# Performance work log

Measured on AMD Instinct MI355X. Metric: run time of the kernel, lower is better.

The kernel has to match this reference:

```python
import jax, jax.numpy as jnp
from jax import lax
import numpy as np

D_MODEL = 1024
BATCH = 1
SEQ = 16384
DEPTH = 4

HEAD_DIM = 64
ROPE_THETA = 10000.0
LN_EPS = 1e-5
NEG_INF = -1e30
Q_BLOCK = 128

NSA_HEADS = 8
NSA_GROUPS = 2
NSA_HPG = NSA_HEADS // NSA_GROUPS
NSA_Q_W = NSA_HEADS * HEAD_DIM
NSA_KV_W = NSA_GROUPS * HEAD_DIM
CMP_LEN = 32
CMP_STRIDE = 16
CMP_HIDDEN = 128
SLC_BLOCK = 64
SLC_RATIO = SLC_BLOCK // CMP_STRIDE
SLC_TOPK = 16
NSA_WINDOW = 512
FORCE_SCORE = 1e6

DIL_PAIRS = ((128, 1), (512, 4), (2048, 16))
DIL_HPG = 4
DIL_HEADS = DIL_HPG * 3
DIL_W = DIL_HEADS * HEAD_DIM
DIL_OUT_W = DIL_HPG * HEAD_DIM

SGU_CHUNK = 128
SGU_GROUPS = 4
SGU_GROUP_CH = 128
SGU_WIDTH = SGU_GROUPS * SGU_GROUP_CH

FFN_DIM = 2816

N_BRANCH = 3
IN_COLS = NSA_Q_W + 6 * NSA_KV_W + N_BRANCH * NSA_HEADS + 3 * DIL_W + 2 * SGU_WIDTH + N_BRANCH * D_MODEL

DEEPNORM_ALPHA = (2 * DEPTH) ** 0.25
DEEPNORM_BETA = (8 * DEPTH) ** -0.25


def layer_norm(x, g, b):
    xf = x.astype(jnp.float32)
    mu = jnp.mean(xf, axis=-1, keepdims=True)
    var = jnp.mean(jnp.square(xf - mu), axis=-1, keepdims=True)
    return ((xf - mu) * lax.rsqrt(var + LN_EPS) * g + b).astype(x.dtype)


def swiglu(x, w_gate, w_up, w_down):
    return (jax.nn.silu(x @ w_gate) * (x @ w_up)) @ w_down


def rope_tables(seq):
    inv = 1.0 / (ROPE_THETA ** (jnp.arange(0, HEAD_DIM, 2, dtype=jnp.float32) / HEAD_DIM))
    ang = jnp.arange(seq, dtype=jnp.float32)[:, None] * inv[None, :]
    return jnp.cos(ang), jnp.sin(ang)


def apply_rope(x, cos, sin):
    half = HEAD_DIM // 2
    shape = (1, x.shape[1]) + (1,) * (x.ndim - 3) + (half,)
    c = cos.reshape(shape).astype(x.dtype)
    s = sin.reshape(shape).astype(x.dtype)
    x1, x2 = x[..., :half], x[..., half:]
    return jnp.concatenate([x1 * c - x2 * s, x2 * c + x1 * s], axis=-1)


def masked_softmax(scores, mask):
    s = jnp.where(mask, scores.astype(jnp.float32), NEG_INF)
    m = jnp.max(s, axis=-1, keepdims=True)
    e = jnp.exp(s - m) * mask
    den = jnp.sum(e, axis=-1, keepdims=True)
    p = e / jnp.maximum(den, 1e-30)
    lse = m[..., 0] + jnp.log(jnp.maximum(den[..., 0], 1e-30))
    return p, lse


def compress_blocks(x, pos, w1, w2):
    B, S, G, Dh = x.shape
    n_cmp = S // CMP_STRIDE
    xp = jnp.pad(x, ((0, 0), (0, CMP_STRIDE), (0, 0), (0, 0)))
    sub = xp.reshape(B, n_cmp + 1, CMP_STRIDE, G, Dh)
    blk = jnp.concatenate([sub[:, :-1], sub[:, 1:]], axis=2) + pos[None, None, :, None, :]
    flat = blk.transpose(0, 1, 3, 2, 4).reshape(B, n_cmp, G, CMP_LEN * Dh)
    return jax.nn.gelu(flat @ w1) @ w2


def nsa_mixer(q, k_c, v_c, k_s, v_s, k_w, v_w, gate, pk_pos, pk_w1, pk_w2, pv_pos, pv_w1, pv_w2, cos, sin):
    B, S = q.shape[:2]
    G, HPG, Dh = NSA_GROUPS, NSA_HPG, HEAD_DIM
    scale = Dh ** -0.5
    n_cmp = S // CMP_STRIDE
    n_slc = S // SLC_BLOCK
    n_blk = S // Q_BLOCK
    top_k = min(SLC_TOPK, n_slc)
    q = q.reshape(B, S, G, HPG, Dh)
    q_rot = apply_rope(q, cos, sin)
    k_s = apply_rope(k_s, cos, sin)
    k_w = apply_rope(k_w, cos, sin)
    kc = compress_blocks(k_c, pk_pos, pk_w1, pk_w2)
    vc = compress_blocks(v_c, pv_pos, pv_w1, pv_w2)
    c_end = jnp.arange(n_cmp) * CMP_STRIDE + (CMP_LEN - 1)
    ks_b = k_s.reshape(B, n_slc, SLC_BLOCK, G, Dh).transpose(0, 3, 1, 2, 4)
    vs_b = v_s.reshape(B, n_slc, SLC_BLOCK, G, Dh).transpose(0, 3, 1, 2, 4)
    kw_p = jnp.pad(k_w, ((0, 0), (NSA_WINDOW, 0), (0, 0), (0, 0)))
    vw_p = jnp.pad(v_w, ((0, 0), (NSA_WINDOW, 0), (0, 0), (0, 0)))
    slc_idx = jnp.arange(n_slc)
    bi = jnp.arange(B)[:, None, None, None]
    gi = jnp.arange(G)[None, :, None, None]

    def block_fn(args):
        blk, qr, qp = args
        t = blk * Q_BLOCK + jnp.arange(Q_BLOCK)
        s_c = jnp.einsum('bqghd,bngd->bghqn', qr, kc) * scale
        p_c, _ = masked_softmax(s_c, c_end[None, :] <= t[:, None])
        o_c = jnp.einsum('bghqn,bngd->bqghd', p_c.astype(vc.dtype), vc)
        imp = jnp.pad(jnp.sum(p_c, axis=2), ((0, 0), (0, 0), (0, 0), (1, SLC_RATIO - 1)))
        p_slc = imp[..., :n_cmp].reshape(B, G, Q_BLOCK, n_slc, SLC_RATIO).sum(-1) + imp[..., SLC_RATIO::SLC_RATIO]
        cur = (t // SLC_BLOCK)[:, None]
        forced = (slc_idx[None] == 0) | (slc_idx[None] == cur) | (slc_idx[None] == cur - 1)
        future = slc_idx[None] * SLC_BLOCK > t[:, None]
        sel_score = jnp.where(forced, FORCE_SCORE, jnp.where(future, -1.0, p_slc))
        _, idx = lax.top_k(sel_score, top_k)
        kg = ks_b[bi, gi, idx].reshape(B, G, Q_BLOCK, top_k * SLC_BLOCK, Dh)
        vg = vs_b[bi, gi, idx].reshape(B, G, Q_BLOCK, top_k * SLC_BLOCK, Dh)
        kpos = (idx[..., None] * SLC_BLOCK + jnp.arange(SLC_BLOCK)).reshape(B, G, Q_BLOCK, top_k * SLC_BLOCK)
        s_s = jnp.einsum('bqghd,bgqkd->bghqk', qp, kg) * scale
        p_s, _ = masked_softmax(s_s, (kpos <= t[None, None, :, None])[:, :, None])
        o_s = jnp.einsum('bghqk,bgqkd->bqghd', p_s.astype(vg.dtype), vg)
        kw = lax.dynamic_slice_in_dim(kw_p, blk * Q_BLOCK, Q_BLOCK + NSA_WINDOW, axis=1)
        vw = lax.dynamic_slice_in_dim(vw_p, blk * Q_BLOCK, Q_BLOCK + NSA_WINDOW, axis=1)
        kpos_w = blk * Q_BLOCK - NSA_WINDOW + jnp.arange(Q_BLOCK + NSA_WINDOW)
        diff = t[:, None] - kpos_w[None, :]
        m_w = (diff >= 0) & (diff < NSA_WINDOW) & (kpos_w[None, :] >= 0)
        s_w = jnp.einsum('bqghd,bkgd->bghqk', qp, kw) * scale
        p_w, _ = masked_softmax(s_w, m_w)
        o_w = jnp.einsum('bghqk,bkgd->bqghd', p_w.astype(vw.dtype), vw)
        return o_c, o_s, o_w

    def to_blocks(x):
        return jnp.moveaxis(x.reshape(B, n_blk, Q_BLOCK, G, HPG, Dh), 1, 0)

    o_c, o_s, o_w = lax.map(block_fn, (jnp.arange(n_blk), to_blocks(q), to_blocks(q_rot)))
    back = lambda o: jnp.moveaxis(o, 0, 1).reshape(B, S, G, HPG, Dh)
    g = jax.nn.sigmoid(gate.reshape(B, S, G, HPG, N_BRANCH))[..., None]
    o = g[..., 0, :] * back(o_c) + g[..., 1, :] * back(o_s) + g[..., 2, :] * back(o_w)
    return o.reshape(B, S, NSA_Q_W)


def dilated_group(q, k, v, span, dil):
    B, S, Hg, Dh = q.shape
    unit = dil * Q_BLOCK
    s_pad = -(-S // unit) * unit
    m_len = s_pad // dil
    n_sub = m_len // Q_BLOCK

    def to_sub(x):
        x = jnp.pad(x, ((0, 0), (0, s_pad - S), (0, 0), (0, 0)))
        x = x.reshape(B, m_len, dil, Hg, Dh).transpose(0, 2, 1, 3, 4)
        return x.reshape(B, dil, n_sub, Q_BLOCK, Hg, Dh)

    def with_prev(x):
        prev = jnp.pad(x, ((0, 0), (0, 0), (1, 0), (0, 0), (0, 0), (0, 0)))[:, :, :-1]
        return jnp.concatenate([prev, x], axis=3)

    qs = to_sub(q)
    ks = with_prev(to_sub(k))
    vs = with_prev(to_sub(v))
    scores = jnp.einsum('brnqhd,brnkhd->brnhqk', qs, ks) * (Dh ** -0.5)
    qi = jnp.arange(Q_BLOCK)[:, None] + Q_BLOCK
    ki = jnp.arange(2 * Q_BLOCK)[None, :]
    delta = qi - ki
    band = (delta >= 0) & (delta <= span)
    first = (jnp.arange(n_sub) == 0)[:, None, None] & (ki < Q_BLOCK)[None]
    mask = (band[None] & ~first)[:, None]
    p, lse = masked_softmax(scores, mask)
    o = jnp.einsum('brnhqk,brnkhd->brnqhd', p.astype(vs.dtype), vs)
    o = o.reshape(B, dil, m_len, Hg, Dh).transpose(0, 2, 1, 3, 4).reshape(B, s_pad, Hg, Dh)[:, :S]
    lse = lse.transpose(0, 1, 2, 4, 3).reshape(B, dil, m_len, Hg).transpose(0, 2, 1, 3).reshape(B, s_pad, Hg)[:, :S]
    return o, lse


def dilated_mixer(q, k, v, cos, sin):
    B, S = q.shape[:2]
    q = apply_rope(q.reshape(B, S, DIL_HEADS, HEAD_DIM), cos, sin)
    k = apply_rope(k.reshape(B, S, DIL_HEADS, HEAD_DIM), cos, sin)
    v = v.reshape(B, S, DIL_HEADS, HEAD_DIM)
    outs, lses = [], []
    for gidx, (win, dil) in enumerate(DIL_PAIRS):
        hs = slice(gidx * DIL_HPG, (gidx + 1) * DIL_HPG)
        o, lse = dilated_group(q[:, :, hs], k[:, :, hs], v[:, :, hs], win // dil, dil)
        outs.append(o)
        lses.append(lse)
    w = jax.nn.softmax(jnp.stack(lses, axis=0), axis=0)
    o = jnp.sum(w[..., None].astype(v.dtype) * jnp.stack(outs, axis=0), axis=0)
    return o.reshape(B, S, DIL_OUT_W)


def sgu_mixer(uv, ln_g, ln_b, w_s, b_s):
    B, S, _ = uv.shape
    uv = jax.nn.gelu(uv)
    u, v = uv[..., :SGU_WIDTH], uv[..., SGU_WIDTH:]
    v = layer_norm(v, ln_g, ln_b)
    vc = v.reshape(B, S // SGU_CHUNK, SGU_CHUNK, SGU_GROUPS, SGU_GROUP_CH)
    causal = jnp.tril(jnp.ones((SGU_CHUNK, SGU_CHUNK), dtype=bool))
    ws = jnp.where(causal[None], w_s, 0)
    sv = jnp.einsum('gts,bnsgc->bntgc', ws, vc) + b_s.T[None, None, :, :, None]
    return u * sv.reshape(B, S, SGU_WIDTH)


def token_mixing(h, w_in, pk_pos, pk_w1, pk_w2, pv_pos, pv_w1, pv_w2, sgu_ln_g, sgu_ln_b, sgu_w, sgu_b,
                 w_branch_a, w_branch_b, w_branch_c, w_out, cos, sin):
    sizes = [NSA_Q_W] + [NSA_KV_W] * 6 + [N_BRANCH * NSA_HEADS, DIL_W, DIL_W, DIL_W, 2 * SGU_WIDTH, N_BRANCH * D_MODEL]
    z = h @ w_in
    parts = jnp.split(z, np.cumsum(sizes)[:-1].tolist(), axis=-1)
    q_a, kc, vc, ks, vs, kw, vw, g_a, q_b, k_b, v_b, uv, g_m = parts
    B, S, _ = h.shape
    kv = lambda t: t.reshape(B, S, NSA_GROUPS, HEAD_DIM)
    y_a = nsa_mixer(q_a, kv(kc), kv(vc), kv(ks), kv(vs), kv(kw), kv(vw), g_a,
                    pk_pos, pk_w1, pk_w2, pv_pos, pv_w1, pv_w2, cos, sin) @ w_branch_a
    y_b = dilated_mixer(q_b, k_b, v_b, cos, sin) @ w_branch_b
    y_c = sgu_mixer(uv, sgu_ln_g, sgu_ln_b, sgu_w, sgu_b) @ w_branch_c
# ... rest of the reference not shown
```

## Files before the change

### kernel.hip

```cpp
#include <hip/hip_runtime.h>
#include <hip/hip_cooperative_groups.h>
#include <cstdio>
#include <cstdint>
#include <cmath>
namespace cg = cooperative_groups;
namespace pg8 {
#define PG8_LAS __attribute__((address_space(3)))
typedef unsigned short bf16_t;
typedef short bf16x8 __attribute__((ext_vector_type(8)));
typedef float f32x4 __attribute__((ext_vector_type(4)));
typedef unsigned u32x4 __attribute__((ext_vector_type(4)));
constexpr int BM = 256, BK = 64, HALF = 128, HTB = HALF * BK * 2  , STAGE_BYTES = 8 * HTB, NXCD = 8, WGM = 8;

__host__ __device__ __forceinline__ int lds_byte(int r, int c) { const int st = (r >> 4) * 2 + (c >> 5), rr = r & 15, cc = c & 31, ob = rr * 64 + cc * 2; return st * 1024 + (ob ^ (((ob >> 9) & 1) << 5)); }
__host__ __device__ __forceinline__ void stage_rc(int b, int& R, int& C) { const int st = b / 1024, sb = b % 1024, swz = sb ^ (((sb >> 9) & 1) << 5); R = (st >> 1) * 16 + swz / 64; C = (st & 1) * 32 + (swz % 64) / 2; }
__host__ __device__ __forceinline__ int perm32(int rho) { const int n = rho >> 4, i = rho & 15; return 8 * (i >> 2) + 4 * n + (i & 3); }

struct Unit { int pm, pn; };
struct Gemm { const bf16_t* A; const bf16_t* Bt; int M, N, K; };

struct StaticOrder {
    int nM, nN, nwg, G, c;
    __host__ __device__ void init(int M, int N, int G_, int c_) { nM = M / BM; nN = N / BM; nwg = nM * nN; G = G_; c = c_; }
    __host__ __device__ bool next(int i, Unit& u) const {
// ... 615 lines not shown
        const float l0 = LSE[(size_t)t * 4 + hi], l1 = LSE[((size_t)S + t) * 4 + hi], l2 = LSE[((size_t)2 * S + t) * 4 + hi];
        const float mx = fmaxf(l0, fmaxf(l1, l2));
        float w0 = fexp2(l0 - mx), w1 = fexp2(l1 - mx), w2 = fexp2(l2 - mx); const float iw = 1.0f / (w0 + w1 + w2); w0 *= iw; w1 *= iw; w2 *= iw;
        const size_t off = (size_t)t * 256 + hi * 64 + ch * 8;
        const u32x4 a = *(const u32x4*)(OD + off), b = *(const u32x4*)(OD + (size_t)S * 256 + off), c = *(const u32x4*)(OD + (size_t)2 * S * 256 + off);
        u32x4 w;
        w.x = pk2(w0 * bflo(a.x) + w1 * bflo(b.x) + w2 * bflo(c.x), w0 * bfhi(a.x) + w1 * bfhi(b.x) + w2 * bfhi(c.x));
        w.y = pk2(w0 * bflo(a.y) + w1 * bflo(b.y) + w2 * bflo(c.y), w0 * bfhi(a.y) + w1 * bfhi(b.y) + w2 * bfhi(c.y));
        w.z = pk2(w0 * bflo(a.z) + w1 * bflo(b.z) + w2 * bflo(c.z), w0 * bfhi(a.z) + w1 * bfhi(b.z) + w2 * bfhi(c.z));
        w.w = pk2(w0 * bflo(a.w) + w1 * bflo(b.w) + w2 * bflo(c.w), w0 * bfhi(a.w) + w1 * bfhi(b.w) + w2 * bfhi(c.w));
        *(u32x4*)(OB + off) = w;
    }
}

__device__ __forceinline__ void sgu_phase(ArgsP a, unsigned char* ws, int l, LAS unsigned char* lds, int tid, int bid, int G) {
    constexpr int VRP = 272;
    const int lane = tid & 63, wave = tid >> 6, r = lane & 15, g = lane >> 4;
    const bf16_t* UVG = (const bf16_t*)(ws + WS_UVG); bf16_t* OC = (bf16_t*)(ws + WS_OC); const bf16_t* WSB = (const bf16_t*)(ws + W_SGU);
    const float* lng = a->in[16] + (size_t)l * 512; const float* lnb = a->in[17] + (size_t)l * 512; const float* sb = a->in[19] + (size_t)l * 512;
    LAS unsigned char* vh = lds;
    for (int u = bid; u < 512; u += G) {
        const int n = u >> 2, grp = u & 3, t0 = n * 128;
        __syncthreads();
        for (int tt = 0; tt < 16; ++tt) {
            const int tl = 16 * wave + tt;
            const u32x4 w = *(const u32x4*)(UVG + (size_t)(t0 + tl) * 1024 + 512 + 8 * lane);
            float v[8] = {bflo(w.x), bfhi(w.x), bflo(w.y), bfhi(w.y), bflo(w.z), bfhi(w.z), bflo(w.w), bfhi(w.w)};
            float s = 0.f;
#pragma unroll
            for (int e = 0; e < 8; ++e) s += v[e];
            const float mean = wave_sum(s) * (1.f / 512); float s2 = 0.f;
#pragma unroll
            for (int e = 0; e < 8; ++e) { v[e] -= mean; s2 += v[e] * v[e]; }
            const float rstd = 1.0f / sqrtf(wave_sum(s2) * (1.f / 512) + LN_EPS);
            if ((lane >> 4) == grp) {
                float y[8];
#pragma unroll
                for (int e = 0; e < 8; ++e) y[e] = v[e] * rstd * lng[8 * lane + e] + lnb[8 * lane + e];
                u32x4 o; o.x = pk2(y[0], y[1]); o.y = pk2(y[2], y[3]); o.z = pk2(y[4], y[5]); o.w = pk2(y[6], y[7]);
                *(LAS u32x4*)(vh + tl * VRP + (8 * lane - 128 * grp) * 2) = o;
            }
        }
        __syncthreads();
        f32x4 acc[8];
#pragma unroll
        for (int c = 0; c < 8; ++c) acc[c] = (f32x4){0.f, 0.f, 0.f, 0.f};
        const int nst = (16 * wave + 15) / 32 + 1;
        for (int ks = 0; ks < nst; ++ks) {
            const bf16x8 bfr = *(const bf16x8*)(WSB + ((size_t)grp * 128 + 16 * wave + r) * 128 + 32 * ks + 8 * g);
            LAS const unsigned char* vb = vh + (32 * ks + 8 * g + (r >> 2)) * VRP + (lane & 3) * 8;
#pragma unroll
            for (int c = 0; c < 8; ++c) { const bf16x8 af = cat8(tr_read(vb + c * 32), tr_read(vb + 4 * VRP + c * 32)); acc[c] = mfma16(af, bfr, acc[c]); }
        }
        const int tl = 16 * wave + r; const float bias = sb[grp * 128 + tl];
        const bf16_t* up = UVG + (size_t)(t0 + tl) * 1024 + grp * 128 + 4 * g; bf16_t* op = OC + (size_t)(t0 + tl) * 512 + grp * 128 + 4 * g;
#pragma unroll
        for (int c = 0; c < 8; ++c) { const u32x2 uw = *(const u32x2*)(up + 16 * c);
            u32x2 w; w.x = pk2(bflo(uw.x) * (acc[c][0] + bias), bfhi(uw.x) * (acc[c][1] + bias)); w.y = pk2(bflo(uw.y) * (acc[c][2] + bias), bfhi(uw.y) * (acc[c][3] + bias));
            *(u32x2*)(op + 16 * c) = w; }
    }
}

__device__ __forceinline__ void cmp_mlp_phase(unsigned char* ws, LAS unsigned char* lds, int tid, int bid, int G) {
    const int lane = tid & 63, wave = tid >> 6, r = lane & 15, g = lane >> 4;
    LAS float* red = (LAS float*)lds; LAS unsigned char* hid = lds + 65536;
    for (int u = bid; u < 256; u += G) {
        const int which = u >> 7, grp = (u >> 6) & 1, rt = u & 63;
        const bf16_t* src = (const bf16_t*)(ws + (which ? WS_VC : WS_KC)); const bf16_t* w1t = (const bf16_t*)(ws + (which ? W_P1V : W_P1K)); const bf16_t* w2t = (const bf16_t*)(ws + (which ? W_P2V : W_P2K));
        const float* pb = (const float*)(ws + W_PB) + which * 128; bf16_t* dst = (bf16_t*)(ws + (which ? WS_VCMP : WS_KCMP));
        f32x4 acc[8];
#pragma unroll
        for (int c = 0; c < 8; ++c) acc[c] = (f32x4){0.f, 0.f, 0.f, 0.f};
        for (int ks = 0; ks < 8; ++ks) {
            const int j = 4 * wave + (ks >> 1), d0 = (ks & 1) * 32 + 8 * g, tok = 16 * (16 * rt + r) + j;
            bf16x8 af = {0, 0, 0, 0, 0, 0, 0, 0};
            if (tok < S) af = *(const bf16x8*)(src + (size_t)tok * 128 + grp * 64 + d0);
#pragma unroll
            for (int c = 0; c < 8; ++c) { const bf16x8 bfr = *(const bf16x8*)(w1t + (size_t)(16 * c + r) * 2048 + 256 * wave + 32 * ks + 8 * g); acc[c] = mfma16(af, bfr, acc[c]); }
        }
        __syncthreads();
#pragma unroll
        for (int c = 0; c < 8; ++c)
#pragma unroll
            for (int i = 0; i < 4; ++i) red[wave * 2048 + (4 * g + i) * 128 + 16 * c + r] = acc[c][i];
        __syncthreads();
#pragma unroll
        for (int q = 0; q < 4; ++q) { const int idx = tid * 4 + q, row = idx >> 7, col = idx & 127; float s = pb[col];
#pragma unroll
            for (int w = 0; w < 8; ++w) s += red[w * 2048 + idx];
            *(LAS bf16_t*)(hid + row * 272 + col * 2) = (bf16_t)f2bf(gelu_tanh(s)); }
        __syncthreads();
        if (wave < 4) {
            f32x4 a2 = {0.f, 0.f, 0.f, 0.f};
#pragma unroll
            for (int ks = 0; ks < 4; ++ks) { const bf16x8 af = *(LAS const bf16x8*)(hid + r * 272 + (32 * ks + 8 * g) * 2); const bf16x8 bfr = *(const bf16x8*)(w2t + (size_t)(16 * wave + r) * 128 + 32 * ks + 8 * g); a2 = mfma16(af, bfr, a2); }
#pragma unroll
            for (int i = 0; i < 4; ++i) dst[((size_t)grp * 1024 + 16 * rt + 4 * g + i) * 64 + 16 * wave + r] = (bf16_t)f2bf(a2[i]);
        }
    }
}

__device__ __forceinline__ void cmp_attn_phase(unsigned char* ws, LAS unsigned char* lds, int tid, int bid, int G) {
    const int lane = tid & 63, wave = tid >> 6, r = lane & 15, g = lane >> 4;
    const bf16_t* Q = (const bf16_t*)(ws + WS_QAR); const float* GA = (const float*)(ws + WS_GA); const float* OA32 = (const float*)(ws + WS_OA32); float* OA32B = (float*)(ws + WS_OA32B); unsigned* SEL = (unsigned*)(ws + WS_SEL);
    LAS unsigned char* Kl = lds; LAS unsigned char* Vl = lds + 128 * RP; LAS float* pslc = (LAS float*)(lds + 65536);
    for (int u = bid; u < 1024; u += G) {
        const int ux = (u & 255) >> 1, uk = u >> 8, tile = uk == 0 ? ux : (uk == 1 ? 255 - ux : (uk == 2 ? 256 + ux : 511 - ux)), grp = u & 1, t0 = tile * 32;
        const bf16_t* Kg = (const bf16_t*)(ws + WS_KCMP) + (size_t)grp * 1024 * 64; const bf16_t* Vg = (const bf16_t*)(ws + WS_VCMP) + (size_t)grp * 1024 * 64;
        const int nk = t0 / 16 + 1;
        const int tokl = 4 * wave + (r >> 2), tok = t0 + tokl, head = r & 3, hh = grp * 4 + head;
        bf16x8 qf[2]; { const bf16_t* qp = Q + (size_t)tok * 512 + hh * 64 + 8 * g; qf[0] = *(const bf16x8*)qp; qf[1] = *(const bf16x8*)(qp + 32); }
        __syncthreads();
        for (int i = tid; i < 32 * 256; i += NTHR) pslc[i] = 0.f;
        float m = -1e30f, l = 0.f;
        const int crow = tid >> 3, cpc = tid & 7;
        u32x4 kr0, kr1, vr0, vr1;
        kr0 = *(const u32x4*)(Kg + (size_t)crow * 64 + cpc * 8); kr1 = *(const u32x4*)(Kg + (size_t)(crow + 64) * 64 + cpc * 8);
        for (int kc = 0; kc < nk; kc += 128) {
            __syncthreads();
            *(LAS u32x4*)(Kl + crow * RP + cpc * 16) = kr0; *(LAS u32x4*)(Kl + (crow + 64) * RP + cpc * 16) = kr1;
            __syncthreads();
            { const int kn = (kc + 128 < nk) ? kc + 128 : 0;
              kr0 = *(const u32x4*)(Kg + (size_t)(kn + crow) * 64 + cpc * 8); kr1 = *(const u32x4*)(Kg + (size_t)(kn + crow + 64) * 64 + cpc * 8); }
            const int nst = ((nk - kc) < 128 ? (nk - kc) : 128);
            for (int st = 0; st * 32 < nst; ++st) {
                const KFrag kf = load_kfrag(Kl + st * 32 * RP, lane);
                float s[8]; scores8(s, kf, qf);
                float mx = -1e30f; unsigned vm = 0;
#pragma unroll
                for (int e = 0; e < 8; ++e) { const int nn = kc + 32 * st + 8 * g + e; const bool ok = 16 * nn + 31 <= tok; vm |= ok ? (1u << e) : 0u; s[e] = ok ? s[e] * QK_SC : -1e30f; mx = fmaxf(mx, s[e]); }
                mx = rmax4(mx);
                const float mn = fmaxf(m, mx); float rs = 0.f;
#pragma unroll
                for (int e = 0; e < 8; ++e) rs += ((vm >> e) & 1u) ? fexp2(s[e] - mn) : 0.f;
                rs = rsum4(rs);
                l = l * fexp2(m - mn) + rs; m = mn;
            }
        }
        const float il = 1.0f / fmaxf(l, 1e-30f);
        f32x4 o[4];
#pragma unroll
        for (int c = 0; c < 4; ++c) o[c] = (f32x4){0.f, 0.f, 0.f, 0.f};
        vr0 = *(const u32x4*)(Vg + (size_t)crow * 64 + cpc * 8); vr1 = *(const u32x4*)(Vg + (size_t)(crow + 64) * 64 + cpc * 8);
        for (int kc = 0; kc < nk; kc += 128) {
            __syncthreads();
            *(LAS u32x4*)(Kl + crow * RP + cpc * 16) = kr0; *(LAS u32x4*)(Kl + (crow + 64) * RP + cpc * 16) = kr1;
            *(LAS u32x4*)(Vl + crow * RP + cpc * 16) = vr0; *(LAS u32x4*)(Vl + (crow + 64) * RP + cpc * 16) = vr1;
            __syncthreads();
            if (kc + 128 < nk) { const int kn = kc + 128;
              kr0 = *(const u32x4*)(Kg + (size_t)(kn + crow) * 64 + cpc * 8); kr1 = *(const u32x4*)(Kg + (size_t)(kn + crow + 64) * 64 + cpc * 8);
              vr0 = *(const u32x4*)(Vg + (size_t)(kn + crow) * 64 + cpc * 8); vr1 = *(const u32x4*)(Vg + (size_t)(kn + crow + 64) * 64 + cpc * 8); }
            const int nst = ((nk - kc) < 128 ? (nk - kc) : 128);
            for (int st = 0; st * 32 < nst; ++st) {
                const KFrag kf = load_kfrag(Kl + st * 32 * RP, lane);
                bf16x8 vf[4]; load_vfrag(vf, Vl + st * 32 * RP, lane);
                float s[8]; scores8(s, kf, qf);
                float p[8];
#pragma unroll
                for (int e = 0; e < 8; ++e) { const int nn = kc + 32 * st + 8 * g + e; const bool ok = 16 * nn + 31 <= tok; p[e] = ok ? fexp2(s[e] * QK_SC - m) * il : 0.f; }
                const bf16x8 pf = pack8(p);
#pragma unroll
                for (int c = 0; c < 4; ++c) o[c] = mfma16(vf[c], pf, o[c]);
                float A = (p[0] + p[1]) + (p[2] + p[3]), B = p[3] + (p[4] + p[5]) + (p[6] + p[7]), C = p[7];
                A += __shfl_xor(A, 1); A += __shfl_xor(A, 2); B += __shfl_xor(B, 1); B += __shfl_xor(B, 2); C += __shfl_xor(C, 1); C += __shfl_xor(C, 2);
                if ((lane & 3) == 0) {
                    const int j0 = (kc + 32 * st) / 4 + 2 * g; float* pp = (float*)(pslc + tokl * 256);
                    atomicAdd(pp + j0, A);
                    if (j0 + 1 < 256) atomicAdd(pp + j0 + 1, B);
                    if (j0 + 2 < 256) atomicAdd(pp + j0 + 2, C);
                }
            }
        }
        { const float sc = GA[(size_t)tok * 24 + hh * 3 + 0];
#pragma unroll
          for (int c = 0; c < 4; ++c) { const size_t off = (size_t)tok * 512 + hh * 64 + 16 * c + 4 * g; *(f32x4*)(OA32B + off) = *(const f32x4*)(OA32 + off) + o[c] * sc; } }
        __syncthreads();
        {
            const unsigned long long lt = (1ull << lane) - 1ull;
#pragma unroll
            for (int tk = 0; tk < 4; ++tk) {
                const int tl = 4 * wave + tk, t = t0 + tl, cur = t >> 6;
                unsigned key[4];
#pragma unroll
                for (int i = 0; i < 4; ++i) { const int j = lane + 64 * i;
                    key[i] = (j > cur) ? 0u : ((j == 0 || j == cur || j == cur - 1) ? 0x7f800000u : (__builtin_bit_cast(unsigned, pslc[tl * 256 + j]) + 1u)); }
                unsigned T = 0;
                for (int bit = 30; bit >= 0; --bit) {
                    const unsigned cand = T | (1u << bit);
                    const int cnt = __builtin_popcountll(__ballot(key[0] >= cand)) + __builtin_popcountll(__ballot(key[1] >= cand)) + __builtin_popcountll(__ballot(key[2] >= cand)) + __builtin_popcountll(__ballot(key[3] >= cand));
                    if (cnt >= 16) T = cand;
                }
                bool sel[4]; int c1 = 0;
#pragma unroll
                for (int i = 0; i < 4; ++i) { sel[i] = key[i] > T; c1 += __builtin_popcountll(__ballot(sel[i])); }
                if (T > 0u) { const int need = 16 - c1; int run = 0;
#pragma unroll
                    for (int i = 0; i < 4; ++i) { const bool eq = key[i] == T; const unsigned long long bm = __ballot(eq); const int rank = run + __builtin_popcountll(bm & lt); sel[i] = sel[i] || (eq && rank < need); run += __builtin_popcountll(bm); } }
#pragma unroll
                for (int i = 0; i < 4; ++i) { const unsigned long long bm = __ballot(sel[i]);
                    if (lane == 0) { SEL[((size_t)t * 2 + grp) * 8 + 2 * i] = (unsigned)bm; SEL[((size_t)t * 2 + grp) * 8 + 2 * i + 1] = (unsigned)(bm >> 32); } }
            }
        }
    }
}

__device__ __forceinline__ void slc_phase(unsigned char* ws, LAS unsigned char* lds, int tid, int bid, int G) {
    const int lane = tid & 63, wave = tid >> 6, r = lane & 15, g = lane >> 4;
    const bf16_t* Q = (const bf16_t*)(ws + WS_QAT); const bf16_t* Kg = (const bf16_t*)(ws + WS_KS); const bf16_t* Vg = (const bf16_t*)(ws + WS_VS);
    const float* GA = (const float*)(ws + WS_GA); const float* OA32 = (const float*)(ws + WS_OA32B); bf16_t* OA = (bf16_t*)(ws + WS_OA); const unsigned* SEL = (const unsigned*)(ws + WS_SEL);
    constexpr int KVB = 128 * RP;
    LAS unsigned* selm = (LAS unsigned*)(lds + 4 * KVB); LAS unsigned* uni = (LAS unsigned*)(lds + 4 * KVB + 2048); LAS unsigned* blist = (LAS unsigned*)(lds + 4 * KVB + 4096);
    for (int u = bid; u < 512; u += G) {
        const int ux = (u & 255) >> 1, tile = (u < 256) ? ux : 255 - ux, grp = u & 1, t0 = tile * 64, cur = tile;
        __syncthreads();
        selm[tid] = SEL[((size_t)(t0 + (tid >> 3)) * 2 + grp) * 8 + (tid & 7)];
        __syncthreads();
        if (tid < 8) { unsigned x = 0; for (int i = 0; i < 64; ++i) x |= selm[i * 8 + tid]; uni[tid] = x; }
        __syncthreads();
        if (tid < 256) {
            const int wq = tid >> 5; unsigned below = 0, total = 0;
#pragma unroll
            for (int w = 0; w < 8; ++w) { const unsigned x = uni[w]; const unsigned pc = __builtin_popcount(x); total += pc; below += (w < wq) ? pc : 0u; }
            const unsigned mine = uni[wq];
            if ((mine >> (tid & 31)) & 1u) blist[below + __builtin_popcount(mine & ((1u << (tid & 31)) - 1u))] = tid;
            if (tid == 0) blist[256] = total;
        }
        __syncthreads();
        const int nblk = __builtin_amdgcn_readfirstlane((int)blist[256]);
        const int tw = t0 + 8 * wave;
        bf16x8 qf[2][2]; float mr[2], l[2]; f32x4 o[2][4]; unsigned mw[2][8];
#pragma unroll
        for (int qt = 0; qt < 2; ++qt) {
            const int tok = tw + 4 * qt + (r >> 2), head = r & 3;
            const bf16_t* qp = Q + (size_t)tok * 512 + (grp * 4 + head) * 64 + 8 * g; const bf16_t* kp = Kg + (size_t)tok * 128 + grp * 64 + 8 * g;
            qf[qt][0] = *(const bf16x8*)qp; qf[qt][1] = *(const bf16x8*)(qp + 32);
            float d = 0.f;
#pragma unroll
            for (int hf = 0; hf < 2; ++hf) { const u32x4 a = __builtin_bit_cast(u32x4, qf[qt][hf]); const u32x4 b = *(const u32x4*)(kp + 32 * hf);
                d += bflo(a.x) * bflo(b.x) + bfhi(a.x) * bfhi(b.x) + bflo(a.y) * bflo(b.y) + bfhi(a.y) * bfhi(b.y) + bflo(a.z) * bflo(b.z) + bfhi(a.z) * bfhi(b.z) + bflo(a.w) * bflo(b.w) + bfhi(a.w) * bfhi(b.w); }
            mr[qt] = rsum4(d) * QK_SC; l[qt] = 0.f;
#pragma unroll
            for (int c = 0; c < 4; ++c) o[qt][c] = (f32x4){0.f, 0.f, 0.f, 0.f};
#pragma unroll
            for (int w = 0; w < 8; ++w) mw[qt][w] = selm[(8 * wave + 4 * qt + (r >> 2)) * 8 + w];
        }
        const int srow = tid >> 3, spc = tid & 7;
        const int nrounds = (nblk + 3) >> 2;
        u32x4 kreg[4], vreg[4];
#pragma unroll
        for (int b = 0; b < 4; ++b) { kreg[b] = (u32x4){0, 0, 0, 0}; vreg[b] = (u32x4){0, 0, 0, 0};
            if (b < nblk) { const int jj = __builtin_amdgcn_readfirstlane((int)blist[b]); const size_t off = (size_t)(64 * jj + srow) * 128 + grp * 64 + spc * 8; kreg[b] = *(const u32x4*)(Kg + off); vreg[b] = *(const u32x4*)(Vg + off); } }
        for (int rd = 0; rd < nrounds; ++rd) {
            __syncthreads();
#pragma unroll
            for (int b = 0; b < 4; ++b) { LAS unsigned char* kb = lds + b * KVB; *(LAS u32x4*)(kb + srow * RP + spc * 16) = kreg[b]; *(LAS u32x4*)(kb + 64 * RP + srow * RP + spc * 16) = vreg[b]; }
            __syncthreads();
#pragma unroll
            for (int b = 0; b < 4; ++b) { const int jb = (rd + 1) * 4 + b;
                if (jb < nblk) { const int jj = __builtin_amdgcn_readfirstlane((int)blist[jb]); const size_t off = (size_t)(64 * jj + srow) * 128 + grp * 64 + spc * 8; kreg[b] = *(const u32x4*)(Kg + off); vreg[b] = *(const u32x4*)(Vg + off); } }
            for (int b = 0; b < 4; ++b) {
                const int jb = rd * 4 + b; if (jb >= nblk) break;
                const int j = __builtin_amdgcn_readfirstlane((int)blist[jb]);
                LAS unsigned char* Kl = lds + b * KVB; LAS unsigned char* Vl = Kl + 64 * RP;
                bool bit[2]; bool need[2];
#pragma unroll
                for (int qt = 0; qt < 2; ++qt) {
                    unsigned wsel = mw[qt][0];
#pragma unroll
                    for (int w = 1; w < 8; ++w) wsel = ((j >> 5) == w) ? mw[qt][w] : wsel;
                    bit[qt] = (wsel >> (j & 31)) & 1u; need[qt] = __ballot(bit[qt]) != 0ull;
                }
                if (need[0] || need[1]) {
                    const bool diag = (j == cur);
#pragma unroll
                    for (int st = 0; st < 2; ++st) {
                        const KFrag kf = load_kfrag(Kl + st * 32 * RP, lane);
                        bf16x8 vf[4]; load_vfrag(vf, Vl + st * 32 * RP, lane);
#pragma unroll
                        for (int qt = 0; qt < 2; ++qt) {
                            if (!need[qt]) continue;
                            const int t = tw + 4 * qt + (r >> 2);
                            float s[8], p[8]; scores8(s, kf, qf[qt]);
#pragma unroll
                            for (int e = 0; e < 8; ++e) { const int key = 64 * j + 32 * st + 8 * g + e; const bool ok = bit[qt] && (!diag || key <= t); p[e] = ok ? fexp2(s[e] * QK_SC - mr[qt]) : 0.f; l[qt] += p[e]; }
                            const bf16x8 pf = pack8(p);
#pragma unroll
                            for (int c = 0; c < 4; ++c) o[qt][c] = mfma16(vf[c], pf, o[qt][c]);
                        }
                    }
                }
            }
        }
#pragma unroll
        for (int qt = 0; qt < 2; ++qt) {
            const int tok = tw + 4 * qt + (r >> 2), head = r & 3, hh = grp * 4 + head;
            const float sc = GA[(size_t)tok * 24 + hh * 3 + 1] / fmaxf(rsum4(l[qt]), 1e-30f);
#pragma unroll
            for (int c = 0; c < 4; ++c) { const size_t off = (size_t)tok * 512 + hh * 64 + 16 * c + 4 * g; const f32x4 b = *(const f32x4*)(OA32 + off); const f32x4 v = b + o[qt][c] * sc;
                u32x2 w; w.x = pk2(v[0], v[1]); w.y = pk2(v[2], v[3]); *(u32x2*)(OA + off) = w; }
        }
    }
}

__device__ __forceinline__ ArgsP opqa() { ArgsP p = (ArgsP)__builtin_amdgcn_kernarg_segment_ptr(); asm volatile("" : "+s"(p)); return p; }
#ifndef MIX_MASK
#define MIX_MASK 0xff
#endif
__global__ void __launch_bounds__(NTHR, 2) fwd_kernel(Args a) {
    extern __shared__ __attribute__((aligned(16))) unsigned char lds_raw[];
    LAS unsigned char* lds = (LAS unsigned char*)lds_raw;
    cg::grid_group grid = cg::this_grid();
    const int tid0 = threadIdx.x, bid0 = blockIdx.x, G0 = gridDim.x;
    #define WSP ArgsP ap = opqa(); int tid = tid0, bid = bid0, G = G0; asm volatile("" : "+v"(tid), "+s"(bid), "+s"(G)); unsigned char* ws = ap->ws; bf16_t* XB = (bf16_t*)(ws + WS_XB); float* V32 = (float*)(ws + WS_V32); bf16_t* H = (bf16_t*)(ws + WS_H); (void)XB; (void)V32; (void)H;
#pragma unroll 1
    for (int l0 = 0; l0 < DEPTH; ++l0) {
        int l = l0; asm volatile("" : "+s"(l));
        { WSP prologue_phase(ap, l, lds, tid, bid, G); }
        grid.sync();
        { WSP pg8::Gemm g{XB, (const bf16_t*)(ws + W_GU1), S, 5632, 1024}; pg8::StaticOrder so; so.init(S, 5632, G, bid); EpiFfn e{H};
          pg8::gemm_phase<EpiFfn, pg8::StaticOrder, true, true>(lds, g, so, e); }
        grid.sync();
        { WSP pg8::Gemm g{H, (const bf16_t*)(ws + W_D1), S, 1024, FF}; pg8::StaticOrder so; so.init(S, 1024, G, bid); EpiRes e{l == 0 ? ap->in[0] : ap->out, V32, 0.5f};
          pg8::gemm_phase<EpiRes, pg8::StaticOrder, true, true>(lds, g, so, e); }
        grid.sync();
        { WSP ln_phase(V32, ap->in[1] + (size_t)l * 3 * D, ap->in[2] + (size_t)l * 3 * D, ap->out, XB, tid, bid, G); }
        grid.sync();
        { WSP pg8::Gemm g{XB, (const bf16_t*)(ws + W_IN), S, NZ, 1024}; pg8::StaticOrder so; so.init(S, NZ, G, bid); EpiZ e{ws};
          pg8::gemm_phase<EpiZ, pg8::StaticOrder, true, true>(lds, g, so, e); }
        grid.sync();
        { WSP cmp_mlp_phase(ws, lds, tid, bid, G); }
        { WSP sgu_phase(ap, ws, l, lds, tid, bid, G); }
        { WSP dil_phase(ws, lds, tid, bid, G); }
        { WSP win_phase(ws, lds, tid, bid, G); }
        grid.sync();
        { WSP dil_combine(ws, tid, bid, G); }
        { WSP cmp_attn_phase(ws, lds, tid, bid, G); }
        grid.sync();
        { WSP slc_phase(ws, lds, tid, bid, G); }
        grid.sync();
        { WSP pg8::Gemm g{(const bf16_t*)(ws + WS_OA), (const bf16_t*)(ws + W_A), S, 1024, 512}; pg8::StaticOrder so; so.init(S, 1024, G, bid); EpiGate e{(const bf16_t*)(ws + WS_GM), (float*)(ws + WS_M32), (bf16_t*)(ws + WS_MB), 0, 0};
          pg8::gemm_phase<EpiGate, pg8::StaticOrder, true, true>(lds, g, so, e); }
        { WSP pg8::Gemm g{(const bf16_t*)(ws + WS_OB), (const bf16_t*)(ws + W_B), S, 1024, 256}; pg8::StaticOrder so; so.init(S, 1024, G, bid); EpiGate e{(const bf16_t*)(ws + WS_GM), (float*)(ws + WS_M32), (bf16_t*)(ws + WS_MB), 1024, 1};
          pg8::gemm_phase<EpiGate, pg8::StaticOrder, true, true>(lds, g, so, e); }
        { WSP pg8::Gemm g{(const bf16_t*)(ws + WS_OC), (const bf16_t*)(ws + W_C), S, 1024, 512}; pg8::StaticOrder so; so.init(S, 1024, G, bid); EpiGate e{(const bf16_t*)(ws + WS_GM), (float*)(ws + WS_M32), (bf16_t*)(ws + WS_MB), 2048, 2};
          pg8::gemm_phase<EpiGate, pg8::StaticOrder, true, true>(lds, g, so, e); }
        grid.sync();
        { WSP pg8::Gemm g{(const bf16_t*)(ws + WS_MB), (const bf16_t*)(ws + W_O), S, 1024, 1024}; pg8::StaticOrder so; so.init(S, 1024, G, bid); EpiRes e{ap->out, V32, 1.0f};
          pg8::gemm_phase<EpiRes, pg8::StaticOrder, true, true>(lds, g, so, e); }
        grid.sync();
        { WSP ln_phase(V32, ap->in[1] + (size_t)l * 3 * D + D, ap->in[2] + (size_t)l * 3 * D + D, ap->out, XB, tid, bid, G); }
        grid.sync();
        { WSP pg8::Gemm g{XB, (const bf16_t*)(ws + W_GU2), S, 5632, 1024}; pg8::StaticOrder so; so.init(S, 5632, G, bid); EpiFfn e{H};
          pg8::gemm_phase<EpiFfn, pg8::StaticOrder, true, true>(lds, g, so, e); }
        grid.sync();
        { WSP pg8::Gemm g{H, (const bf16_t*)(ws + W_D2), S, 1024, FF}; pg8::StaticOrder so; so.init(S, 1024, G, bid); EpiRes e{ap->out, V32, 0.5f};
          pg8::gemm_phase<EpiRes, pg8::StaticOrder, true, true>(lds, g, so, e); }
        grid.sync();
        { WSP ln_phase(V32, ap->in[1] + (size_t)l * 3 * D + 2 * D, ap->in[2] + (size_t)l * 3 * D + 2 * D, ap->out, XB, tid, bid, G); }
        grid.sync();
    }
    #undef WSP
}

extern "C" void kernel_launch(void* const* d_in, const int* in_sizes, int n_in, void* d_out, int out_size, void* d_ws, size_t ws_size, hipStream_t stream) {
    static int grid = 0;
    if (grid == 0) {
        if (n_in != 24 || in_sizes[0] != S * D || out_size != S * D || ws_size < WS_END) { fprintf(stderr, "kernel_launch: unexpected shapes (n_in %d, in0 %d, out %d, ws %zu)\n", n_in, n_in > 0 ? in_sizes[0] : -1, out_size, ws_size); grid = -1; return; }
        int dev = 0, cus = 0, per_cu = 0;
        hipGetDevice(&dev); hipDeviceGetAttribute(&cus, hipDeviceAttributeMultiprocessorCount, dev);
        if (hipFuncSetAttribute((const void*)fwd_kernel, hipFuncAttributeMaxDynamicSharedMemorySize, LDS_BYTES) != hipSuccess) { fprintf(stderr, "kernel_launch: hipFuncSetAttribute failed\n"); grid = -1; return; }
        if (hipOccupancyMaxActiveBlocksPerMultiprocessor(&per_cu, (const void*)fwd_kernel, NTHR, LDS_BYTES) != hipSuccess || per_cu < 1) { fprintf(stderr, "kernel_launch: occupancy query gave %d\n", per_cu); per_cu = 1; }
        (void)hipGetLastError();
        grid = cus;
    }
    if (grid < 0) return;
    Args a{};
    for (int i = 0; i < 24; ++i) a.in[i] = (const float*)d_in[i];
    a.out = (float*)d_out; a.ws = (unsigned char*)d_ws;
    for (int d = 0; d < 32; ++d) { const float p = (float)pow(10000.0, (double)d / 32.0); a.inv[d] = 1.0f / p; }
    void* args[] = {&a};
    hipError_t e = hipLaunchCooperativeKernel((const void*)fwd_kernel, dim3(grid), dim3(NTHR), args, LDS_BYTES, stream);
    if (e != hipSuccess) fprintf(stderr, "cooperative launch failed: %s (grid %d)\n", hipGetErrorString(e), grid);
}
```

Measured before the change: 8.617 ms.

## Replace cooperative grid.sync with hierarchical per-XCD atomic barrier

Replaces most cooperative-groups grid syncs with a custom two-level barrier. Workgroups first arrive on a per-XCD counter, then one leader per XCD meets at a top-level counter and releases its XCD through a generation flag. The barrier state sits in a workspace region that is zeroed by a memset before each launch. The goal is to cut the cost of the roughly 15 grid-wide syncs per layer by keeping most atomic traffic inside each XCD. The risks are the extra memset per call, a possible overlap between the barrier region and existing workspace buffers, and a timeout path that could silently break synchronisation.

```diff
diff --git a/kernel.hip b/kernel.hip
--- a/kernel.hip
+++ b/kernel.hip
@@ -941,6 +941,74 @@
     }
 }
 
+#define XB_TMO      128
+#define XB_XCNT(j)  (256  + 64 * (j))
+#define XB_XSUB(j)  (1280 + 64 * (j))
+#define XB_XGEN(j)  (2304 + 64 * (j))
+#define XB_TOP      3328
+#define XB_TOPGEN   3392
+#define XCD_BAR_WORDS 3456
+#define XB_SPIN_CAP (1u << 18)
+
+__device__ __forceinline__ unsigned xb_ld(unsigned* p)              { return __hip_atomic_load(p, __ATOMIC_RELAXED, __HIP_MEMORY_SCOPE_AGENT); }
+__device__ __forceinline__ unsigned xb_add(unsigned* p, unsigned v) { return __hip_atomic_fetch_add(p, v, __ATOMIC_RELAXED, __HIP_MEMORY_SCOPE_AGENT); }
+__device__ __forceinline__ unsigned xb_xcc_id() { return (unsigned)__builtin_amdgcn_s_getreg((3 << 11) | 20) & 0xFu; }
+#define XB_SPIN(cond, bar) do { unsigned _sp = 0; while (cond) { __builtin_amdgcn_s_sleep(1); \
+    if ((++_sp & 255u) == 0u) { if (xb_ld(&(bar)[XB_TMO])) break; if (_sp > XB_SPIN_CAP) { atomicAdd(&(bar)[XB_TMO], 1u); break; } } } } while (0)
+
+struct XcdBarrier {
+    unsigned* bar; unsigned x;
+    volatile LAS unsigned* st;
+};
+
+__device__ __forceinline__ XcdBarrier xcd_barrier_post(unsigned* bar, volatile LAS unsigned* st) {
+    XcdBarrier b; b.bar = bar; b.x = xb_xcc_id(); b.st = st;
+    if (threadIdx.x == 0) (void)xb_add(&bar[XB_XCNT(b.x)], 1u);
+    return b;
+}
+__device__ __forceinline__ void xcd_barrier_complete(unsigned* bar, unsigned x, unsigned& nloc, unsigned& nx) {
+    const unsigned G = gridDim.x * gridDim.y * gridDim.z;
+    unsigned sum, cnt, mine, sp = 0u;
+    for (;;) {
+        sum = 0u; cnt = 0u; mine = 0u;
+#pragma unroll
+        for (unsigned j = 0; j < 16; ++j) { const unsigned c = xb_ld(&bar[XB_XCNT(j)]); sum += c; cnt += (c > 0u) ? 1u : 0u; mine = (j == x) ? c : mine; }
+        if (sum == G) break;
+        __builtin_amdgcn_s_sleep(1);
+        if ((++sp & 255u) == 0u) { if (xb_ld(&bar[XB_TMO])) break; if (sp > XB_SPIN_CAP) { atomicAdd(&bar[XB_TMO], 1u); break; } }
+    }
+    nloc = mine > 0u ? mine : 1u; nx = cnt > 0u ? cnt : 1u;
+}
+
+__device__ __forceinline__ void xcd_barrier(const XcdBarrier& b) {
+    asm volatile("s_waitcnt vmcnt(0)" ::: "memory");
+    __syncthreads();
+    if (threadIdx.x == 0) {
+        unsigned* bar = b.bar;
+        __builtin_amdgcn_s_waitcnt(0);
+        unsigned nloc = b.st[0], nx = b.st[1];
+        if (nloc == 0u) { xcd_barrier_complete(bar, b.x, nloc, nx); b.st[0] = nloc; b.st[1] = nx; }
+        const unsigned old = xb_add(&bar[XB_XSUB(b.x)], 1u);
+        const unsigned gen = old / nloc;
+        if (old + 1u == (gen + 1u) * nloc) {
+            __builtin_amdgcn_fence(__ATOMIC_RELEASE, "agent");
+            asm volatile("s_waitcnt vmcnt(0)" ::: "memory");
+            const unsigned og = xb_add(&bar[XB_TOP], 1u);
+            const unsigned tg = og / nx;
+            if (og + 1u == (tg + 1u) * nx) xb_add(&bar[XB_TOPGEN], 1u);
+            else XB_SPIN(xb_ld(&bar[XB_TOPGEN]) == tg, bar);
+            __builtin_amdgcn_fence(__ATOMIC_ACQUIRE, "agent");
+            xb_add(&bar[XB_XGEN(b.x)], 1u);
+            asm volatile("s_waitcnt vmcnt(0)" ::: "memory");
+        } else {
+            XB_SPIN(xb_ld(&bar[XB_XGEN(b.x)]) == gen, bar);
+            __builtin_amdgcn_fence(__ATOMIC_ACQUIRE, "agent");
+            asm volatile("s_waitcnt vmcnt(0)" ::: "memory");
+        }
+    }
+    __syncthreads();
+}
+
 __device__ __forceinline__ ArgsP opqa() { ArgsP p = (ArgsP)__builtin_amdgcn_kernarg_segment_ptr(); asm volatile("" : "+s"(p)); return p; }
 #ifndef MIX_MASK
 #define MIX_MASK 0xff
@@ -950,55 +1018,61 @@
     LAS unsigned char* lds = (LAS unsigned char*)lds_raw;
     cg::grid_group grid = cg::this_grid();
     const int tid0 = threadIdx.x, bid0 = blockIdx.x, G0 = gridDim.x;
+    volatile LAS unsigned* MISC = (volatile LAS unsigned*)(lds + LDS_BYTES - 64);
+    if (tid0 < 16) MISC[tid0] = 0u;
+    __syncthreads();
+    { ArgsP ap0 = opqa(); (void)xcd_barrier_post((unsigned*)(ap0->ws + 16384), MISC); }
+    #define GRID_BAR() do { ArgsP apb = opqa(); XcdBarrier xb_; xb_.bar = (unsigned*)(apb->ws + 16384); xb_.x = xb_xcc_id(); xb_.st = MISC; xcd_barrier(xb_); } while (0)
     #define WSP ArgsP ap = opqa(); int tid = tid0, bid = bid0, G = G0; asm volatile("" : "+v"(tid), "+s"(bid), "+s"(G)); unsigned char* ws = ap->ws; bf16_t* XB = (bf16_t*)(ws + WS_XB); float* V32 = (float*)(ws + WS_V32); bf16_t* H = (bf16_t*)(ws + WS_H); (void)XB; (void)V32; (void)H;
 #pragma unroll 1
     for (int l0 = 0; l0 < DEPTH; ++l0) {
         int l = l0; asm volatile("" : "+s"(l));
         { WSP prologue_phase(ap, l, lds, tid, bid, G); }
-        grid.sync();
+        if (l == 0) grid.sync(); else GRID_BAR();
         { WSP pg8::Gemm g{XB, (const bf16_t*)(ws + W_GU1), S, 5632, 1024}; pg8::StaticOrder so; so.init(S, 5632, G, bid); EpiFfn e{H};
           pg8::gemm_phase<EpiFfn, pg8::StaticOrder, true, true>(lds, g, so, e); }
-        grid.sync();
+        GRID_BAR();
         { WSP pg8::Gemm g{H, (const bf16_t*)(ws + W_D1), S, 1024, FF}; pg8::StaticOrder so; so.init(S, 1024, G, bid); EpiRes e{l == 0 ? ap->in[0] : ap->out, V32, 0.5f};
           pg8::gemm_phase<EpiRes, pg8::StaticOrder, true, true>(lds, g, so, e); }
-        grid.sync();
+        GRID_BAR();
         { WSP ln_phase(V32, ap->in[1] + (size_t)l * 3 * D, ap->in[2] + (size_t)l * 3 * D, ap->out, XB, tid, bid, G); }
-        grid.sync();
+        GRID_BAR();
         { WSP pg8::Gemm g{XB, (const bf16_t*)(ws + W_IN), S, NZ, 1024}; pg8::StaticOrder so; so.init(S, NZ, G, bid); EpiZ e{ws};
           pg8::gemm_phase<EpiZ, pg8::StaticOrder, true, true>(lds, g, so, e); }
-        grid.sync();
+        GRID_BAR();
         { WSP cmp_mlp_phase(ws, lds, tid, bid, G); }
         { WSP sgu_phase(ap, ws, l, lds, tid, bid, G); }
         { WSP dil_phase(ws, lds, tid, bid, G); }
         { WSP win_phase(ws, lds, tid, bid, G); }
-        grid.sync();
+        GRID_BAR();
         { WSP dil_combine(ws, tid, bid, G); }
         { WSP cmp_attn_phase(ws, lds, tid, bid, G); }
-        grid.sync();
+        GRID_BAR();
         { WSP slc_phase(ws, lds, tid, bid, G); }
-        grid.sync();
+        GRID_BAR();
         { WSP pg8::Gemm g{(const bf16_t*)(ws + WS_OA), (const bf16_t*)(ws + W_A), S, 1024, 512}; pg8::StaticOrder so; so.init(S, 1024, G, bid); EpiGate e{(const bf16_t*)(ws + WS_GM), (float*)(ws + WS_M32), (bf16_t*)(ws + WS_MB), 0, 0};
           pg8::gemm_phase<EpiGate, pg8::StaticOrder, true, true>(lds, g, so, e); }
         { WSP pg8::Gemm g{(const bf16_t*)(ws + WS_OB), (const bf16_t*)(ws + W_B), S, 1024, 256}; pg8::StaticOrder so; so.init(S, 1024, G, bid); EpiGate e{(const bf16_t*)(ws + WS_GM), (float*)(ws + WS_M32), (bf16_t*)(ws + WS_MB), 1024, 1};
           pg8::gemm_phase<EpiGate, pg8::StaticOrder, true, true>(lds, g, so, e); }
         { WSP pg8::Gemm g{(const bf16_t*)(ws + WS_OC), (const bf16_t*)(ws + W_C), S, 1024, 512}; pg8::StaticOrder so; so.init(S, 1024, G, bid); EpiGate e{(const bf16_t*)(ws + WS_GM), (float*)(ws + WS_M32), (bf16_t*)(ws + WS_MB), 2048, 2};
           pg8::gemm_phase<EpiGate, pg8::StaticOrder, true, true>(lds, g, so, e); }
-        grid.sync();
+        GRID_BAR();
         { WSP pg8::Gemm g{(const bf16_t*)(ws + WS_MB), (const bf16_t*)(ws + W_O), S, 1024, 1024}; pg8::StaticOrder so; so.init(S, 1024, G, bid); EpiRes e{ap->out, V32, 1.0f};
           pg8::gemm_phase<EpiRes, pg8::StaticOrder, true, true>(lds, g, so, e); }
-        grid.sync();
+        GRID_BAR();
         { WSP ln_phase(V32, ap->in[1] + (size_t)l * 3 * D + D, ap->in[2] + (size_t)l * 3 * D + D, ap->out, XB, tid, bid, G); }
-        grid.sync();
+        GRID_BAR();
         { WSP pg8::Gemm g{XB, (const bf16_t*)(ws + W_GU2), S, 5632, 1024}; pg8::StaticOrder so; so.init(S, 5632, G, bid); EpiFfn e{H};
           pg8::gemm_phase<EpiFfn, pg8::StaticOrder, true, true>(lds, g, so, e); }
-        grid.sync();
+        GRID_BAR();
         { WSP pg8::Gemm g{H, (const bf16_t*)(ws + W_D2), S, 1024, FF}; pg8::StaticOrder so; so.init(S, 1024, G, bid); EpiRes e{ap->out, V32, 0.5f};
           pg8::gemm_phase<EpiRes, pg8::StaticOrder, true, true>(lds, g, so, e); }
-        grid.sync();
+        GRID_BAR();
         { WSP ln_phase(V32, ap->in[1] + (size_t)l * 3 * D + 2 * D, ap->in[2] + (size_t)l * 3 * D + 2 * D, ap->out, XB, tid, bid, G); }
-        grid.sync();
+        GRID_BAR();
     }
     #undef WSP
+    #undef GRID_BAR
 }
 
 extern "C" void kernel_launch(void* const* d_in, const int* in_sizes, int n_in, void* d_out, int out_size, void* d_ws, size_t ws_size, hipStream_t stream) {
@@ -1017,6 +1091,7 @@
     for (int i = 0; i < 24; ++i) a.in[i] = (const float*)d_in[i];
     a.out = (float*)d_out; a.ws = (unsigned char*)d_ws;
     for (int d = 0; d < 32; ++d) { const float p = (float)pow(10000.0, (double)d / 32.0); a.inv[d] = 1.0f / p; }
+    if (hipMemsetAsync(d_ws, 0, 1u << 20, stream) != hipSuccess) { fprintf(stderr, "kernel_launch: hipMemsetAsync failed\n"); return; }
     void* args[] = {&a};
     hipError_t e = hipLaunchCooperativeKernel((const void*)fwd_kernel, dim3(grid), dim3(NTHR), args, LDS_BYTES, stream);
     if (e != hipSuccess) fprintf(stderr, "cooperative launch failed: %s (grid %d)\n", hipGetErrorString(e), grid);
```

Result: faster. 7.581 ms (-12.0%).
